# Kernel optimization log

Measured on AMD Instinct MI355X. Metric: run time of the kernel, lower is better.

Reference implementation:

```python
"""One layer of a hybrid autoregressive decoder trunk.

Layer (sandwich RMSNorm around every sub-layer, macaron half-step FFNs):
  x = x + 1/2 * PostNorm(SwiGLU_1(PreNorm(x)))
  x = x +       PostNorm(Mixer(PreNorm(x)))
  x = x + 1/2 * PostNorm(SwiGLU_2(PreNorm(x)))
Mixer = parallel head groups (Hymba style) behind ONE combined input projection:
  columns [0:512)     -> multi-scale causal pooling mixer (PoolFormer style), 4 channel groups,
                         trailing windows 2/4/8/16 via cumulative sums, minus the token,
                         per-group linear map, per-channel scale
  columns [512:1280)  -> sliding-window (128) GQA with per-head attention sinks (gpt-oss style),
                         8 query heads / 2 kv heads, head_dim 64, partial rotary (first 16 dims,
                         theta 500000), computed in banded 128-query blocks
  each group output is RMS-normalised, concatenated (1024 wide) and mapped by ONE output projection.
Inputs: x (BATCH, SEQ, D_MODEL) float32, positions (BATCH, SEQ) int32, per-layer weights stacked on a
leading DEPTH axis. Output: (BATCH, SEQ, D_MODEL).
"""
import jax, jax.numpy as jnp
from jax import lax

D_MODEL = 1024
BATCH = 4
SEQ = 8192
DEPTH = 1

POOL_WINDOWS = (2, 4, 8, 16)
POOL_WIDTH = D_MODEL // 2
POOL_GROUP = POOL_WIDTH // len(POOL_WINDOWS)
HEAD_DIM = 64
N_HEADS = (D_MODEL // 2) // HEAD_DIM
N_KV_HEADS = 2
ATTN_WIDTH = N_HEADS * HEAD_DIM
KV_WIDTH = N_KV_HEADS * HEAD_DIM
WINDOW = 128
BLOCK = 128
ROPE_THETA = 500000.0
ROT_DIM = HEAD_DIM // 4
MIX_WIDTH = POOL_WIDTH + ATTN_WIDTH
IN_WIDTH = POOL_WIDTH + ATTN_WIDTH + 2 * KV_WIDTH
D_FF = 2816
EPS = 1e-6
NEG_INF = -1e30


def rms_norm(x, g):
    xf = x.astype(jnp.float32)
    y = xf * lax.rsqrt(jnp.mean(xf * xf, axis=-1, keepdims=True) + EPS)
    return (y * g.astype(jnp.float32)).astype(x.dtype)


def swiglu(h, w_gu, w_down):
    gate, up = jnp.split(h @ w_gu, 2, axis=-1)
    return (jax.nn.silu(gate) * up) @ w_down


def pool_mix(u, w_pool, pool_scale):
    B, S, C = u.shape
    uf = u.astype(jnp.float32)
    cs = jnp.concatenate([jnp.zeros((B, 1, C), jnp.float32), jnp.cumsum(uf, axis=1)], axis=1)
    t = jnp.arange(S)
    outs = []
    for g, w in enumerate(POOL_WINDOWS):
        lo, hi = g * POOL_GROUP, (g + 1) * POOL_GROUP
        start = jnp.maximum(t + 1 - w, 0)
        cnt = (t + 1 - start).astype(jnp.float32)
        csg = cs[:, :, lo:hi]
        mean = (csg[:, 1:] - csg[:, start]) / cnt[None, :, None]
        outs.append(mean - uf[:, :, lo:hi])
    d = jnp.stack(outs, axis=2).astype(u.dtype)
    y = jnp.einsum('bsgc,gcd->bsgd', d, w_pool).reshape(B, S, POOL_WIDTH)
    return y * pool_scale


def apply_partial_rope(x, cos, sin):
    half = ROT_DIM // 2
    x1, x2 = x[..., :half], x[..., half:ROT_DIM]
    rot = jnp.concatenate([x1 * cos - x2 * sin, x2 * cos + x1 * sin], axis=-1)
    return jnp.concatenate([rot, x[..., ROT_DIM:]], axis=-1)


def swa_with_sinks(q, k, v, sinks):
    B, S = q.shape[0], q.shape[1]
    nb = S // BLOCK
    G = N_HEADS // N_KV_HEADS
    qb = q.reshape(B, nb, BLOCK, N_KV_HEADS, G, HEAD_DIM)
    pad = ((0, 0), (BLOCK, 0), (0, 0), (0, 0))
    kp = jnp.pad(k, pad).reshape(B, nb + 1, BLOCK, N_KV_HEADS, HEAD_DIM)
    vp = jnp.pad(v, pad).reshape(B, nb + 1, BLOCK, N_KV_HEADS, HEAD_DIM)
    kb = jnp.concatenate([kp[:, :-1], kp[:, 1:]], axis=2)
    vb = jnp.concatenate([vp[:, :-1], vp[:, 1:]], axis=2)
    s = jnp.einsum('bnqkgd,bnjkd->bnkgqj', qb, kb,
                   preferred_element_type=jnp.float32) * (HEAD_DIM ** -0.5)
    qi = jnp.arange(BLOCK)[:, None]
    kj = jnp.arange(2 * BLOCK)[None, :]
    diff = qi + BLOCK - kj
    band = (diff >= 0) & (diff < WINDOW)
    key_abs = jnp.arange(nb)[:, None] * BLOCK - BLOCK + kj
    valid = band[None] & (key_abs >= 0)[:, None, :]
    s = jnp.where(valid[None, :, None, None], s, NEG_INF)
    sink = jnp.broadcast_to(sinks.astype(jnp.float32).reshape(1, 1, N_KV_HEADS, G, 1, 1),
                            s.shape[:-1] + (1,))
    p = jax.nn.softmax(jnp.concatenate([s, sink], axis=-1), axis=-1)[..., :-1]
    o = jnp.einsum('bnkgqj,bnjkd->bnqkgd', p.astype(v.dtype), vb)
    return o.reshape(B, S, ATTN_WIDTH)


def token_mixer(h, cos, sin, w_in, w_pool, pool_scale, sinks, g_pool, g_attn, w_out):
    B, S, _ = h.shape
    z = h @ w_in
    u = z[..., :POOL_WIDTH]
    q = z[..., POOL_WIDTH:MIX_WIDTH].reshape(B, S, N_HEADS, HEAD_DIM)
    k = z[..., MIX_WIDTH:MIX_WIDTH + KV_WIDTH].reshape(B, S, N_KV_HEADS, HEAD_DIM)
    v = z[..., MIX_WIDTH + KV_WIDTH:].reshape(B, S, N_KV_HEADS, HEAD_DIM)
    pool_out = pool_mix(u, w_pool, pool_scale)
    q = apply_partial_rope(q, cos, sin)
    k = apply_partial_rope(k, cos, sin)
    attn_out = swa_with_sinks(q, k, v, sinks)
    y = jnp.concatenate([rms_norm(pool_out, g_pool), rms_norm(attn_out, g_attn)], axis=-1)
    return y @ w_out


def setup_inputs(seed: int = 0) -> dict:
    key = jax.random.key(seed)
    ks = jax.random.split(key, 24)
    f32 = jnp.float32

    def w(k, shape, fan_in):
        return jax.random.normal(k, shape, f32) * fan_in ** -0.5

    def gain(k, n):
        return 1.0 + 0.05 * jax.random.normal(k, (DEPTH, n), f32)

    x = jax.random.normal(ks[0], (BATCH, SEQ, D_MODEL), f32)
    offset = jax.random.randint(ks[1], (BATCH, 1), 0, 4096, jnp.int32)
    positions = offset + jnp.arange(SEQ, dtype=jnp.int32)[None, :]
    return {
        "x": x,
        "positions": positions,
        "ffn1_pre": gain(ks[2], D_MODEL),
        "ffn1_w_gu": w(ks[3], (DEPTH, D_MODEL, 2 * D_FF), D_MODEL),
        "ffn1_w_down": w(ks[4], (DEPTH, D_FF, D_MODEL), D_FF),
        "ffn1_post": gain(ks[5], D_MODEL),
        "mix_pre": gain(ks[6], D_MODEL),
        "w_in": w(ks[7], (DEPTH, D_MODEL, IN_WIDTH), D_MODEL),
        "w_pool": w(ks[8], (DEPTH, len(POOL_WINDOWS), POOL_GROUP, POOL_GROUP), POOL_GROUP),
        "pool_scale": 0.5 + 0.05 * jax.random.normal(ks[9], (DEPTH, POOL_WIDTH), f32),
        "sinks": 0.5 * jax.random.normal(ks[10], (DEPTH, N_HEADS), f32),
        "g_pool": gain(ks[11], POOL_WIDTH),
        "g_attn": gain(ks[12], ATTN_WIDTH),
        "w_out": w(ks[13], (DEPTH, MIX_WIDTH, D_MODEL), MIX_WIDTH),
        "mix_post": gain(ks[14], D_MODEL),
        "ffn2_pre": gain(ks[15], D_MODEL),
        "ffn2_w_gu": w(ks[16], (DEPTH, D_MODEL, 2 * D_FF), D_MODEL),
        "ffn2_w_down": w(ks[17], (DEPTH, D_FF, D_MODEL), D_FF),
        "ffn2_post": gain(ks[18], D_MODEL),
    }


def reference(x, positions, ffn1_pre, ffn1_w_gu, ffn1_w_down, ffn1_post,
              mix_pre, w_in, w_pool, pool_scale, sinks, g_pool, g_attn, w_out, mix_post,
              ffn2_pre, ffn2_w_gu, ffn2_w_down, ffn2_post):
    inv_freq = ROPE_THETA ** (-jnp.arange(0, ROT_DIM, 2, dtype=jnp.float32) / ROT_DIM)
    ang = positions.astype(jnp.float32)[..., None] * inv_freq
    cos = jnp.cos(ang)[:, :, None, :].astype(x.dtype)
    sin = jnp.sin(ang)[:, :, None, :].astype(x.dtype)
    for l in range(DEPTH):
        h = swiglu(rms_norm(x, ffn1_pre[l]), ffn1_w_gu[l], ffn1_w_down[l])
        x = x + 0.5 * rms_norm(h, ffn1_post[l])
        h = token_mixer(rms_norm(x, mix_pre[l]), cos, sin, w_in[l], w_pool[l], pool_scale[l],
                        sinks[l], g_pool[l], g_attn[l], w_out[l])
        x = x + rms_norm(h, mix_post[l])
        h = swiglu(rms_norm(x, ffn2_pre[l]), ffn2_w_gu[l], ffn2_w_down[l])
        x = x + 0.5 * rms_norm(h, ffn2_post[l])
    return x
```

## Files before the change

kernel.hip:

```cpp
#include <hip/hip_runtime.h>
#include <hip/hip_cooperative_groups.h>
#include <cstdio>
#include <cstdint>
namespace cg = cooperative_groups;
namespace pg8 {
#define PG8_LAS __attribute__((address_space(3)))
typedef unsigned short bf16_t;
typedef short bf16x8 __attribute__((ext_vector_type(8)));
typedef float f32x4 __attribute__((ext_vector_type(4)));
typedef unsigned u32x4 __attribute__((ext_vector_type(4)));
constexpr int BM = 256, BK = 64, HALF = 128, HTB = HALF * BK * 2  , STAGE_BYTES = 8 * HTB, NXCD = 8, WGM = 8;

__host__ __device__ __forceinline__ int lds_byte(int r, int c) { const int st = (r >> 4) * 2 + (c >> 5), rr = r & 15, cc = c & 31, ob = rr * 64 + cc * 2; return st * 1024 + (ob ^ (((ob >> 9) & 1) << 5)); }
__host__ __device__ __forceinline__ void stage_rc(int b, int& R, int& C) { const int st = b / 1024, sb = b % 1024, swz = sb ^ (((sb >> 9) & 1) << 5); R = (st >> 1) * 16 + swz / 64; C = (st & 1) * 32 + (swz % 64) / 2; }
__host__ __device__ __forceinline__ int perm32(int rho) { const int n = rho >> 4, i = rho & 15; return 8 * (i >> 2) + 4 * n + (i & 3); }

struct Unit { int pm, pn; };
struct Gemm { const bf16_t* A; const bf16_t* Bt; int M, N, K; };

struct StaticOrder {
    int nM, nN, nwg, G, c;
    __host__ __device__ void init(int M, int N, int G_, int c_) { nM = M / BM; nN = N / BM; nwg = nM * nN; G = G_; c = c_; }
    __host__ __device__ bool next(int i, Unit& u) const {
        const long L = (long)i * G + c; if (L >= nwg) return false;
// ... 177 lines not shown
            PG8_BAR; PG8_WAIT_L(0); PG8_MMA(0, 1, At, B1); PG8_BAR;
            PG8_LDA(At, 1, 1); PG8_STAGE(PG8_SA(1, 0), a3, voffA);
            PG8_BAR; PG8_WAIT_L(0); PG8_MMA(1, 0, At, B0); PG8_BAR; PG8_SCHED;
            PG8_STAGE(PG8_SB(1, 1), b3 + hstep, voffB);
            PG8_WAIT_V(6); PG8_BAR; PG8_MMA(1, 1, At, B1); PG8_BAR;
            }
        }
        if constexpr (ALIGN_EPI) { if (wr == 0) PG8_BAR; }
        if constexpr (!Epi::AFTER_DRAIN) { E(acc, cur, wr, wc, fr, fq); S.done(cur); }
        if (!has_next) break;
#pragma unroll
        for (int a = 0; a < 2; ++a)
#pragma unroll
            for (int b = 0; b < 2; ++b)
#pragma unroll
                for (int m = 0; m < 4; ++m)
#pragma unroll
                    for (int n = 0; n < 2; ++n) acc[a][b][m][n] = (f32x4){0.f, 0.f, 0.f, 0.f};
        cur = nxt; cA = nA; cB = nB; ++ui;
        if constexpr (ALIGN_EPI) { if (wr == 1) PG8_BAR; }
    }
    PG8_WAIT_V(0);
    if constexpr (!ALIGN_EPI) { if (wr == 0) PG8_BAR; }
    PG8_BAR;
    if constexpr (Epi::AFTER_DRAIN) { E.fused(acc, cur, wr, wc, fr, fq, lds, wid, lane); S.done(cur); }
#undef PG8_SA
#undef PG8_SB
#undef PG8_STAGE
#undef PG8_LDA
#undef PG8_LDB
#undef PG8_MMA
#undef PG8_WAIT_V
#undef PG8_WAIT_L
#undef PG8_BAR
#undef PG8_SCHED
}
}
constexpr int BATCH = 4, SEQ = 8192, D = 1024, M = BATCH * SEQ, FF = 2816, NGU = 2 * FF, NIN = 1280, NBLK = M / 128, NB_SEQ = SEQ / 128;
constexpr float EPS = 1e-6f;
constexpr float QSCALE = 0.125f * 1.4426950408889634f;
constexpr float LOG2E = 1.4426950408889634f;
constexpr int NWAVES = 8, NTHREADS = 512;
constexpr size_t MiB = 1u << 20;
constexpr size_t WS_WGU1 = 0, WS_WGU2 = 11 * MiB, WS_WD1 = 22 * MiB, WS_WD2 = 28 * MiB, WS_WIN = 34 * MiB, WS_WOUT = 37 * MiB, WS_WPOOL = 39 * MiB, WS_CS = 40 * MiB;
constexpr size_t WS_CTL = 46 * MiB, CTL_BYTES = 16384;
constexpr size_t WS_A = 48 * MiB, WS_HD = 112 * MiB, WS_H = 176 * MiB, WS_Z = 176 * MiB, WS_VT = 256 * MiB, WS_Y = 264 * MiB, WS_XR = 352 * MiB, WS_END = 416 * MiB;
static_assert((size_t)NGU * D * 2 <= 11 * MiB && (size_t)D * FF * 2 <= 6 * MiB && (size_t)NIN * D * 2 <= 3 * MiB && (size_t)M * 16 * 4 <= 8 * MiB, "ws map");
static_assert(WS_Z + (size_t)M * NIN * 2 <= WS_VT && WS_VT + (size_t)M * 128 * 2 <= WS_Y && WS_Y + (size_t)M * D * 2 <= WS_END && WS_H + (size_t)M * FF * 2 <= WS_XR && WS_XR + (size_t)M * D * 2 <= WS_END, "ws map 2");
constexpr int LDS_BYTES = 147456;
constexpr int KL_OFF = 0, KL_PITCH = 144, VL_OFF = 36864, VL_PITCH = 520, DL_OFF = 36864 + 33280, DL_PITCH = 272, SS_OFF = DL_OFF + 34816;
constexpr int UL_OFF = 0, UL_PITCH = 272, UL_ROWS = 143;
static_assert(UL_OFF + UL_ROWS * UL_PITCH <= DL_OFF, "U tile overlays K|V only");
static_assert(SS_OFF + 16 * 128 * 4 <= 131072, "mixer LDS");
constexpr int MISC_OFF = 131072 + 320;

#define LAS __attribute__((address_space(3)))
typedef unsigned short bf16;
typedef unsigned u32x4 __attribute__((ext_vector_type(4)));
typedef unsigned u32x2 __attribute__((ext_vector_type(2)));
typedef float f32x4 __attribute__((ext_vector_type(4)));
typedef float f32x16 __attribute__((ext_vector_type(16)));
typedef short bf16x8 __attribute__((ext_vector_type(8)));
using pg8::cvtpk;
__device__ __forceinline__ float bflo(unsigned w) { return __uint_as_float(w << 16); }
__device__ __forceinline__ float bfhi(unsigned w) { return __uint_as_float(w & 0xffff0000u); }
__device__ __forceinline__ float wave_sum(float v) {
#pragma unroll
    for (int o = 1; o < 64; o <<= 1) v += __shfl_xor(v, o);
    return v;
}
__device__ __forceinline__ float half_sum32(float v) {
#pragma unroll
    for (int o = 1; o < 32; o <<= 1) v += __shfl_xor(v, o);
    return v;
}
__device__ __forceinline__ int crow(int r, int hi) { return (r & 3) + 8 * (r >> 2) + 4 * hi; }

struct Args {
    const float* x; const int* pos;
    const float *ffn1_pre, *ffn1_wgu, *ffn1_wd, *ffn1_post, *mix_pre, *w_in, *w_pool, *pool_scale, *sinks, *g_pool, *g_attn, *w_out, *mix_post, *ffn2_pre, *ffn2_wgu, *ffn2_wd, *ffn2_post;
    float* out; unsigned char* ws; int ph_lo, ph_hi;
};

__device__ __forceinline__ int dest_row(int mode, int n) {
    if (mode == 1) { return n < FF ? ((n >> 7) * 256 + (n & 127)) : ((((n - FF) >> 7) * 256) + 128 + ((n - FF) & 127)); }
    if (mode == 2) { if (n >= 512 && n < 1152) { const int d = n & 63; const int p = (d >= 4 && d < 8) ? d + 4 : ((d >= 8 && d < 12) ? d - 4 : d); return (n - d) + p; } return n; }
    return n;
}
__device__ __forceinline__ void transpose_item(const float* W, int K, int N, bf16* WT, int mode, LAS float* scr, int item, int lane) {
    const int nblk = N / 32, kb = item / nblk, nb = item % nblk, k0 = 64 * kb, n0 = 32 * nb;
#pragma unroll 8
    for (int i = 0; i < 32; ++i) { const int kk = 2 * i + (lane >> 5); scr[kk * 33 + (lane & 31)] = W[(size_t)(k0 + kk) * N + n0 + (lane & 31)]; }
    asm volatile("s_waitcnt lgkmcnt(0)" ::: "memory");
    const int c = lane & 7;
#pragma unroll
    for (int j = 0; j < 4; ++j) { const int n = (lane >> 3) + 8 * j; const LAS float* s = scr + (8 * c) * 33 + n;
        u32x4 o; o.x = cvtpk(s[0 * 33], s[1 * 33]); o.y = cvtpk(s[2 * 33], s[3 * 33]); o.z = cvtpk(s[4 * 33], s[5 * 33]); o.w = cvtpk(s[6 * 33], s[7 * 33]);
        *(u32x4*)(WT + (size_t)dest_row(mode, n0 + n) * K + k0 + 8 * c) = o; }
    asm volatile("s_waitcnt lgkmcnt(0)" ::: "memory");
}
__device__ __forceinline__ void sincos_f(float a, float& sn, float& cn) {
    const double ad = (double)a; const double q = __builtin_rint(ad * 0.63661977236758134308);
    const float r = (float)__builtin_fma(-q, 1.57079632679489661923, ad); const int qi = ((int)q) & 3;
    const float z = r * r;
    const float s = r + r * z * (-1.6666654611e-1f + z * (8.3321608736e-3f + z * (-1.9515295891e-4f)));
    const float c = 1.0f - 0.5f * z + z * z * (4.166664568298827e-2f + z * (-1.388731625493765e-3f + z * 2.443315711809948e-5f));
    sn = (qi == 0) ? s : (qi == 1) ? c : (qi == 2) ? -s : -c;
// ... 65 lines not shown
};

__device__ __forceinline__ XcdBarrier xcd_barrier_post(unsigned* bar, volatile LAS unsigned* st) {
    XcdBarrier b; b.bar = bar; b.x = xb_xcc_id(); b.st = st;
    if (threadIdx.x == 0) (void)xb_add(&bar[XB_XCNT(b.x)], 1u);
    return b;
}
__device__ __forceinline__ void xcd_barrier_complete(unsigned* bar, unsigned x, unsigned& nloc, unsigned& nx) {
    const unsigned G = gridDim.x * gridDim.y * gridDim.z;
    unsigned sum, cnt, mine, sp = 0u;
    for (;;) {
        sum = 0u; cnt = 0u; mine = 0u;
#pragma unroll
        for (unsigned j = 0; j < 16; ++j) { const unsigned c = xb_ld(&bar[XB_XCNT(j)]); sum += c; cnt += (c > 0u) ? 1u : 0u; mine = (j == x) ? c : mine; }
        if (sum == G) break;
        __builtin_amdgcn_s_sleep(1);
        if ((++sp & 255u) == 0u) { if (xb_ld(&bar[XB_TMO])) break; if (sp > XB_SPIN_CAP) { atomicAdd(&bar[XB_TMO], 1u); break; } }
    }
    nloc = mine > 0u ? mine : 1u; nx = cnt > 0u ? cnt : 1u;
}

__device__ __forceinline__ void xcd_barrier(const XcdBarrier& b) {
    asm volatile("s_waitcnt vmcnt(0)" ::: "memory");
    __syncthreads();
    if (threadIdx.x == 0) {
        unsigned* bar = b.bar;
        __builtin_amdgcn_s_waitcnt(0);
        unsigned nloc = b.st[0], nx = b.st[1];
        if (nloc == 0u) { xcd_barrier_complete(bar, b.x, nloc, nx); b.st[0] = nloc; b.st[1] = nx; }
        const unsigned old = xb_add(&bar[XB_XSUB(b.x)], 1u);
        const unsigned gen = old / nloc;
        if (old + 1u == (gen + 1u) * nloc) {
            __builtin_amdgcn_fence(__ATOMIC_RELEASE, "agent");
            asm volatile("s_waitcnt vmcnt(0)" ::: "memory");
            const unsigned og = xb_add(&bar[XB_TOP], 1u);
            const unsigned tg = og / nx;
            if (og + 1u == (tg + 1u) * nx) xb_add(&bar[XB_TOPGEN], 1u);
            else XB_SPIN(xb_ld(&bar[XB_TOPGEN]) == tg, bar);
            __builtin_amdgcn_fence(__ATOMIC_ACQUIRE, "agent");
            xb_add(&bar[XB_XGEN(b.x)], 1u);
            asm volatile("s_waitcnt vmcnt(0)" ::: "memory");
        } else {
            XB_SPIN(xb_ld(&bar[XB_XGEN(b.x)]) == gen, bar);
            __builtin_amdgcn_fence(__ATOMIC_ACQUIRE, "agent");
            asm volatile("s_waitcnt vmcnt(0)" ::: "memory");
        }
    }
    __syncthreads();
}
#define MFMA32(a, b, c) __builtin_amdgcn_mfma_f32_32x32x16_bf16((a), (b), (c), 0, 0, 0)
__device__ __forceinline__ void load8(const bf16* p, float (&f)[8]) { const u32x4 w = *(const u32x4*)p;
    f[0] = bflo(w.x); f[1] = bfhi(w.x); f[2] = bflo(w.y); f[3] = bfhi(w.y); f[4] = bflo(w.z); f[5] = bfhi(w.z); f[6] = bflo(w.w); f[7] = bfhi(w.w); }

__device__ __forceinline__ void mixer_block(LAS unsigned char* lds, int blk, const bf16* Z, const bf16* Vt, const bf16* WpT, const float* pool_scale, const float* sinks,
                                            const float* g_pool, const float* g_attn, bf16* Y, int tid, int wid, int lane) {
    const int b = blk / NB_SEQ, n = blk % NB_SEQ;
    const int r32 = lane & 31, hi = lane >> 5, rg = wid & 3, ch = wid >> 2;
    LAS float* SS = (LAS float*)(lds + SS_OFF);
    const size_t rowbase = (size_t)blk * 128;
    u32x4 pre[5];
#define POOL_LOAD(gg) do { _Pragma("unroll") for (int k = 0; k < 5; ++k) { const int i = tid + NTHREADS * k, jr = i >> 4, c = i & 15; pre[k] = (u32x4){0u, 0u, 0u, 0u}; \
        if (jr < UL_ROWS && n * 128 + jr - 15 >= 0) pre[k] = *(const u32x4*)(Z + (ptrdiff_t)((ptrdiff_t)rowbase + jr - 15) * NIN + (gg) * 128 + c * 8); } } while (0)
    POOL_LOAD(0);
#pragma unroll 1
    for (int g = 0; g < 4; ++g) {
        const int w = 2 << g;
#pragma unroll
        for (int k = 0; k < 5; ++k) { const int i = tid + NTHREADS * k, jr = i >> 4, c = i & 15; if (jr < UL_ROWS) *(LAS u32x4*)(lds + UL_OFF + jr * UL_PITCH + c * 16) = pre[k]; }
        __syncthreads();
        if (g < 3) POOL_LOAD(g + 1);
        {
            const int c8 = tid & 15, t0 = (tid >> 4) * 4;
            const LAS unsigned char* ub = lds + UL_OFF + 15 * UL_PITCH + c8 * 16;
            float s[8], uv[8];
#pragma unroll
            for (int i = 0; i < 8; ++i) s[i] = 0.f;
#define LDU(row) do { const u32x4 w_ = *(const LAS u32x4*)(ub + (row) * UL_PITCH); uv[0] = bflo(w_.x); uv[1] = bfhi(w_.x); uv[2] = bflo(w_.y); uv[3] = bfhi(w_.y); uv[4] = bflo(w_.z); uv[5] = bfhi(w_.z); uv[6] = bflo(w_.w); uv[7] = bfhi(w_.w); } while (0)
            for (int j = t0 - w + 1; j < t0; ++j) { LDU(j);
#pragma unroll
                for (int i = 0; i < 8; ++i) s[i] += uv[i]; }
#pragma unroll
            for (int tt = 0; tt < 4; ++tt) { const int t = t0 + tt;
                LDU(t);
#pragma unroll
                for (int i = 0; i < 8; ++i) s[i] += uv[i];
                const int sp = n * 128 + t; const int cnt = (sp + 1 < w) ? sp + 1 : w; const float inv = 1.0f / (float)cnt;
                u32x4 o; o.x = cvtpk(s[0] * inv - uv[0], s[1] * inv - uv[1]); o.y = cvtpk(s[2] * inv - uv[2], s[3] * inv - uv[3]);
                o.z = cvtpk(s[4] * inv - uv[4], s[5] * inv - uv[5]); o.w = cvtpk(s[6] * inv - uv[6], s[7] * inv - uv[7]);
                *(LAS u32x4*)(lds + DL_OFF + t * DL_PITCH + c8 * 16) = o;
                LDU(t - w + 1);
#pragma unroll
                for (int i = 0; i < 8; ++i) s[i] -= uv[i]; }
#undef LDU
        }
        __syncthreads();
        {
            f32x16 a0, a1;
#pragma unroll
            for (int i = 0; i < 16; ++i) { a0[i] = 0.f; a1[i] = 0.f; }
            const bf16* wp = WpT + (size_t)g * 16384 + (size_t)(64 * ch + r32) * 128 + 8 * hi;
#pragma unroll
            for (int ks = 0; ks < 8; ++ks) {
                const bf16x8 A = *(const LAS bf16x8*)(lds + DL_OFF + (32 * rg + r32) * DL_PITCH + (16 * ks + 8 * hi) * 2);
                const bf16x8 B0 = *(const bf16x8*)(wp + 16 * ks), B1 = *(const bf16x8*)(wp + 32 * 128 + 16 * ks);
                a0 = MFMA32(A, B0, a0); a1 = MFMA32(A, B1, a1);
            }
            const int c0 = g * 128 + 64 * ch + r32;
            const float ps0 = pool_scale[c0], ps1 = pool_scale[c0 + 32];
            bf16* ybase = Y + (rowbase + 32 * rg + 4 * hi) * D + c0; asm volatile("" : "+v"(ybase));
            LAS float* ssb = SS + (g * 2 + ch) * 128 + 32 * rg + 4 * hi;
#pragma unroll
            for (int r = 0; r < 16; ++r) { const int ro = (r & 3) + 8 * (r >> 2); const float v0 = a0[r] * ps0, v1 = a1[r] * ps1;
                const float q = half_sum32(v0 * v0 + v1 * v1);
                if (r32 == 0) ssb[ro] = q;
                bf16* yp = ybase + ro * D; yp[0] = (bf16)(cvtpk(v0, 0.f) & 0xffffu); yp[32] = (bf16)(cvtpk(v1, 0.f) & 0xffffu); }
        }
    }
#undef POOL_LOAD
#pragma unroll 1
    for (int kh = 0; kh < 2; ++kh) {
        const bf16* qp = Z + (rowbase + 32 * rg + r32) * NIN + 512 + (kh * 4 + 2 * ch) * 64 + 8 * hi;
        bf16x8 qr[4];
#pragma unroll
        for (int d0 = 0; d0 < 4; ++d0) qr[d0] = *(const bf16x8*)(qp + 16 * d0);
#pragma unroll
        for (int i = tid; i < 2048; i += NTHREADS) {
            const int key = i >> 3, c = i & 7; const bool valid = (n > 0) || (key >= 128);
            u32x4 v = (u32x4){0u, 0u, 0u, 0u};
            if (valid) v = *(const u32x4*)(Z + (rowbase + key - 128) * NIN + 1024 + kh * 64 + c * 8);
            *(LAS u32x4*)(lds + KL_OFF + key * KL_PITCH + c * 16) = v;
        }
#pragma unroll
        for (int i = tid; i < 2048; i += NTHREADS) {
            const int d = i >> 5, c = i & 31; const bool valid = (n > 0) || (c >= 16);
            u32x4 v = (u32x4){0u, 0u, 0u, 0u};
            if (valid) v = *(const u32x4*)(Vt + ((size_t)((b * 2 + kh) * 64 + d)) * SEQ + n * 128 - 128 + c * 8);
            LAS u32x2* dst = (LAS u32x2*)(lds + VL_OFF + d * VL_PITCH + c * 16);
            dst[0] = (u32x2){v.x, v.y}; dst[1] = (u32x2){v.z, v.w};
        }
        __syncthreads();
#pragma unroll 1
        for (int gi = 0; gi < 2; ++gi) {
            const int h = kh * 4 + 2 * ch + gi;
            f32x16 S[5];
#pragma unroll
            for (int t = 0; t < 5; ++t) {
#pragma unroll
                for (int i = 0; i < 16; ++i) S[t][i] = 0.f;
#pragma unroll
                for (int d0 = 0; d0 < 4; ++d0) { const bf16x8 kf = *(const LAS bf16x8*)(lds + KL_OFF + (32 * (rg + t) + r32) * KL_PITCH + (16 * d0 + 8 * hi) * 2);
                    S[t] = MFMA32(kf, qr[d0], S[t]); }
                if (t & 1) __builtin_amdgcn_sched_barrier(0);
            }
            if (gi == 0) {
#pragma unroll
                for (int d0 = 0; d0 < 4; ++d0) qr[d0] = *(const bf16x8*)(qp + 64 + 16 * d0);
            }
            const float sinkl = sinks[h] * LOG2E;
            float mx = sinkl;
#pragma unroll
            for (int t = 0; t < 5; ++t)
#pragma unroll
                for (int r = 0; r < 16; ++r) {
                    const bool tv = (n > 0) || (rg + t >= 4);
                    const bool valid = (t == 0) ? (tv && (crow(r, hi) > r32)) : (t == 4) ? (crow(r, hi) <= r32) : tv;
                    const float sv = valid ? S[t][r] : -1e30f; S[t][r] = sv; mx = fmaxf(mx, sv); }
            mx = fmaxf(mx, __shfl_xor(mx, 32));
            float sum = 0.f;
#pragma unroll
            for (int t = 0; t < 5; ++t)
#pragma unroll
                for (int r = 0; r < 16; ++r) { const float p = __builtin_amdgcn_exp2f(S[t][r] - mx); S[t][r] = p; sum += p; }
            sum += __shfl_xor(sum, 32);
            sum += __builtin_amdgcn_exp2f(sinkl - mx);
            const float linv = 1.0f / sum;
            f32x16 o0, o1;
#pragma unroll
            for (int i = 0; i < 16; ++i) { o0[i] = 0.f; o1[i] = 0.f; }
#pragma unroll
            for (int t = 0; t < 5; ++t)
#pragma unroll
                for (int s = 0; s < 2; ++s) {
                    u32x4 pw; pw.x = cvtpk(S[t][8 * s + 0], S[t][8 * s + 1]); pw.y = cvtpk(S[t][8 * s + 2], S[t][8 * s + 3]); pw.z = cvtpk(S[t][8 * s + 4], S[t][8 * s + 5]); pw.w = cvtpk(S[t][8 * s + 6], S[t][8 * s + 7]);
                    const bf16x8 pa = __builtin_bit_cast(bf16x8, pw);
                    const int keyb = 32 * (rg + t) + 16 * s + 4 * hi;
                    const LAS unsigned char* vb = lds + VL_OFF + r32 * VL_PITCH + keyb * 2;
                    const u32x2 l0 = *(const LAS u32x2*)(vb), h0 = *(const LAS u32x2*)(vb + 16);
                    const u32x2 l1 = *(const LAS u32x2*)(vb + 32 * VL_PITCH), h1 = *(const LAS u32x2*)(vb + 32 * VL_PITCH + 16);
                    const bf16x8 v0 = __builtin_bit_cast(bf16x8, ((u32x4){l0.x, l0.y, h0.x, h0.y})), v1 = __builtin_bit_cast(bf16x8, ((u32x4){l1.x, l1.y, h1.x, h1.y}));
                    o0 = MFMA32(pa, v0, o0); o1 = MFMA32(pa, v1, o1);
                    if (s == 1) __builtin_amdgcn_sched_barrier(0);
                }
            bf16* ybase = Y + (rowbase + 32 * rg + 4 * hi) * D + 512 + h * 64 + r32; asm volatile("" : "+v"(ybase));
            LAS float* ssb = SS + (8 + h) * 128 + 32 * rg + 4 * hi;
#pragma unroll
            for (int r = 0; r < 16; ++r) { const int ro = (r & 3) + 8 * (r >> 2); const float li = __shfl(linv, ro + 4 * hi);
                const float v0 = o0[r] * li, v1 = o1[r] * li;
                const float q = half_sum32(v0 * v0 + v1 * v1);
                if (r32 == 0) ssb[ro] = q;
                bf16* yp = ybase + ro * D; yp[0] = (bf16)(cvtpk(v0, 0.f) & 0xffffu); yp[32] = (bf16)(cvtpk(v1, 0.f) & 0xffffu); }
        }
        __syncthreads();
    }
#pragma unroll 4
    for (int i = tid; i < 128 * 128; i += NTHREADS) {
        const int row = i >> 7, c = i & 127, col = c * 8, half = col >> 9;
        float ss = 0.f;
#pragma unroll
        for (int k = 0; k < 8; ++k) ss += SS[(half * 8 + k) * 128 + row];
        const float rs = 1.0f / sqrtf(ss * (1.0f / 512.0f) + EPS);
        const float* gp = (half ? g_attn : g_pool) + (col & 511);
        const f32x4 g0 = *(const f32x4*)gp, g1 = *(const f32x4*)(gp + 4);
        bf16* yp = Y + (rowbase + row) * D + col; float f[8]; load8(yp, f);
        u32x4 o; o.x = cvtpk(f[0] * rs * g0.x, f[1] * rs * g0.y); o.y = cvtpk(f[2] * rs * g0.z, f[3] * rs * g0.w); o.z = cvtpk(f[4] * rs * g1.x, f[5] * rs * g1.y); o.w = cvtpk(f[6] * rs * g1.z, f[7] * rs * g1.w);
        *(u32x4*)yp = o;
    }
    __syncthreads();
}
__global__ void __launch_bounds__(NTHREADS, 2) hybrid_fwd(Args args) {
    extern __shared__ __attribute__((aligned(16))) unsigned char lds_raw[];
    LAS unsigned char* lds = (LAS unsigned char*)lds_raw;
    cg::grid_group grid = cg::this_grid();
    const int tid = threadIdx.x, lane = tid & 63, wid = __builtin_amdgcn_readfirstlane(tid >> 6);
    const int G = gridDim.x, bx = blockIdx.x;
    const int vcu = (G % 8 == 0) ? (bx % 8) * (G / 8) + bx / 8 : bx;
    const int gw = vcu * NWAVES + wid, NGW = G * NWAVES;
    unsigned char* ws = args.ws;
    bf16 *Wgu1 = (bf16*)(ws + WS_WGU1), *Wgu2 = (bf16*)(ws + WS_WGU2), *Wd1 = (bf16*)(ws + WS_WD1), *Wd2 = (bf16*)(ws + WS_WD2), *Win = (bf16*)(ws + WS_WIN), *Wout = (bf16*)(ws + WS_WOUT), *WpT = (bf16*)(ws + WS_WPOOL);
    float* CS = (float*)(ws + WS_CS);
    bf16 *A = (bf16*)(ws + WS_A), *HD = (bf16*)(ws + WS_HD), *H = (bf16*)(ws + WS_H), *Z = (bf16*)(ws + WS_Z), *Vt = (bf16*)(ws + WS_VT), *Y = (bf16*)(ws + WS_Y), *XR = (bf16*)(ws + WS_XR);
    const int lo = args.ph_lo, hi = args.ph_hi;
#define IN(k) (lo <= (k) && (k) < hi)
#define SEAM(k) do { if (IN(k) && IN((k) + 1)) { if ((k) == 0) grid.sync(); else xcd_barrier(bar); } } while (0)
    if (tid < 32) ((LAS unsigned*)(lds + MISC_OFF))[tid] = 0u;
    __syncthreads();
    XcdBarrier bar; bar.bar = (unsigned*)(ws + WS_CTL); bar.x = 0; bar.st = nullptr;
    if (hi - lo > 1) bar = xcd_barrier_post((unsigned*)(ws + WS_CTL), (volatile LAS unsigned*)(lds + MISC_OFF) + 8);

    if (IN(0)) {
        LAS float* scr = (LAS float*)(lds + wid * 16384);
        constexpr int I_GU = (D / 64) * (NGU / 32), I_DN = (FF / 64) * (D / 32), I_IN = (D / 64) * (NIN / 32), I_OUT = (D / 64) * (D / 32), I_PL = 4 * 2 * 4;
        constexpr int NITEMS = 2 * I_GU + 2 * I_DN + I_IN + I_OUT + I_PL;
        for (int it = gw; it < NITEMS; it += NGW) {
            int r = it;
            if (r < I_GU) { transpose_item(args.ffn1_wgu, D, NGU, Wgu1, 1, scr, r, lane); continue; } r -= I_GU;
            if (r < I_GU) { transpose_item(args.ffn2_wgu, D, NGU, Wgu2, 1, scr, r, lane); continue; } r -= I_GU;
            if (r < I_DN) { transpose_item(args.ffn1_wd, FF, D, Wd1, 0, scr, r, lane); continue; } r -= I_DN;
            if (r < I_DN) { transpose_item(args.ffn2_wd, FF, D, Wd2, 0, scr, r, lane); continue; } r -= I_DN;
            if (r < I_IN) { transpose_item(args.w_in, D, NIN, Win, 2, scr, r, lane); continue; } r -= I_IN;
            if (r < I_OUT) { transpose_item(args.w_out, D, D, Wout, 0, scr, r, lane); continue; } r -= I_OUT;
            { const int g = r >> 3; transpose_item(args.w_pool + (size_t)g * 16384, 128, 128, WpT + (size_t)g * 16384, 0, scr, r & 7, lane); }
        }
        for (int idx = vcu * NTHREADS + tid; idx < M * 8; idx += G * NTHREADS) {
            const int row = idx >> 3, i = idx & 7; const float ang = (float)args.pos[row] * inv_freq(i);
            float sn, cn; sincos_f(ang, sn, cn); CS[(size_t)row * 16 + i] = cn; CS[(size_t)row * 16 + 8 + i] = sn;
        }
        prenorm_rows(args.x, args.ffn1_pre, A, gw, NGW, lane);
    }
    SEAM(0);
    if (IN(1)) {
        pg8::Gemm g{A, Wgu1, M, NGU, D}; pg8::StaticOrder S; S.init(M, NGU, G, bx); pg8::EpiSwiGLU E{H, FF};
        pg8::gemm_phase<pg8::EpiSwiGLU, pg8::StaticOrder, true, true>(lds, g, S, E);
    }
    SEAM(1);
    if (IN(2)) {
        pg8::Gemm g{H, Wd1, M, D, FF}; pg8::StaticOrder S; S.init(M, D, G, bx); pg8::EpiBf16<0> E{HD, D, nullptr, 0, 0, 1.f};
        pg8::gemm_phase<pg8::EpiBf16<0>, pg8::StaticOrder, true, true>(lds, g, S, E);
    }
    SEAM(2);
// ... 66 lines not shown
```

Measured before the change: 1.433 ms.

## Keep mixer outputs in registers and write normalized Y once via LDS staging

The mixer block used to write unnormalized pool and attention outputs to global Y with scattered 2-byte stores, then reread Y to apply the group RMS norm and gains and wrote it again. Now each wave keeps its packed outputs in registers. Once the per-row sum-of-squares table is ready, it applies the scale and gain and stages each 32x64 tile through a per-wave LDS buffer so it can be written as coalesced 16-byte stores. The loops are split into templated, fully unrolled helpers. This removes a full global read-modify-write of Y and the uncoalesced stores, at the cost of 64 extra live registers per thread and 33 KB more LDS, which may hurt occupancy or cause spills.

```diff
diff --git a/kernel.hip b/kernel.hip
--- a/kernel.hip
+++ b/kernel.hip
@@ -253,7 +253,9 @@
 constexpr int UL_OFF = 0, UL_PITCH = 272, UL_ROWS = 143;
 static_assert(UL_OFF + UL_ROWS * UL_PITCH <= DL_OFF, "U tile overlays K|V only");
 static_assert(SS_OFF + 16 * 128 * 4 <= 131072, "mixer LDS");
-constexpr int MISC_OFF = 131072 + 320;
+constexpr int RS_OFF = SS_OFF + 16 * 128 * 4, STG_OFF = RS_OFF + 1024;
+constexpr int MISC_OFF = STG_OFF + 32768;
+static_assert(MISC_OFF >= 131072 && MISC_OFF + 128 <= LDS_BYTES && STG_OFF % 16 == 0, "LDS map");
 
 #define LAS __attribute__((address_space(3)))
 typedef unsigned short bf16;
@@ -425,169 +427,199 @@
 __device__ __forceinline__ void load8(const bf16* p, float (&f)[8]) { const u32x4 w = *(const u32x4*)p;
     f[0] = bflo(w.x); f[1] = bfhi(w.x); f[2] = bflo(w.y); f[3] = bfhi(w.y); f[4] = bflo(w.z); f[5] = bfhi(w.z); f[6] = bflo(w.w); f[7] = bfhi(w.w); }
 
+#define OPAQUE_V(x) asm volatile("" : "+v"(x))
+#define OPAQUE_S(x) asm volatile("" : "+s"(x))
+struct MixCtx { LAS unsigned char* lds; const bf16* Z; const bf16* Vt; const bf16* WpT; const float* pool_scale; const float* sinks; bf16* Y; size_t rowbase; int b, n, tid, lane, r32, hi, rg, ch; };
+
+__device__ __forceinline__ void pool_load(const MixCtx& c, int g, u32x4 (&pre)[5]) {
+#pragma unroll
+    for (int k = 0; k < 5; ++k) { const int i = c.tid + NTHREADS * k, jr = i >> 4, cc = i & 15; pre[k] = (u32x4){0u, 0u, 0u, 0u};
+        if (jr < UL_ROWS && c.n * 128 + jr - 15 >= 0) pre[k] = *(const u32x4*)(c.Z + (ptrdiff_t)((ptrdiff_t)c.rowbase + jr - 15) * NIN + g * 128 + cc * 8); }
+}
+template <int G> __device__ __forceinline__ void pool_group(const MixCtx& c, u32x4 (&pre)[5], unsigned (&kp)[16]) {
+    constexpr int w = 2 << G;
+    LAS unsigned char* lds = c.lds; int tid = c.tid, lane_ = c.lane, wid_ = c.rg + 4 * c.ch; OPAQUE_V(tid); OPAQUE_V(lane_); OPAQUE_S(wid_);
+    const int r32 = lane_ & 31, hi = lane_ >> 5, rg = wid_ & 3, ch = wid_ >> 2;
+#pragma unroll
+    for (int k = 0; k < 5; ++k) { const int i = tid + NTHREADS * k, jr = i >> 4, cc = i & 15; if (jr < UL_ROWS) *(LAS u32x4*)(lds + UL_OFF + jr * UL_PITCH + cc * 16) = pre[k]; }
+    __syncthreads();
+    if (G < 3) pool_load(c, G + 1, pre);
+    {
+        const int c8 = tid & 15, t0 = (tid >> 4) * 4;
+        const LAS unsigned char* ub = lds + UL_OFF + (15 + t0) * UL_PITCH + c8 * 16;
+        float s[8], uv[8];
+#pragma unroll
+        for (int i = 0; i < 8; ++i) s[i] = 0.f;
+#define LDU(row) do { const u32x4 w_ = *(const LAS u32x4*)(ub + (row) * UL_PITCH); uv[0] = bflo(w_.x); uv[1] = bfhi(w_.x); uv[2] = bflo(w_.y); uv[3] = bfhi(w_.y); uv[4] = bflo(w_.z); uv[5] = bfhi(w_.z); uv[6] = bflo(w_.w); uv[7] = bfhi(w_.w); } while (0)
+#pragma unroll
+        for (int j = 1 - w; j < 0; ++j) { LDU(j);
+#pragma unroll
+            for (int i = 0; i < 8; ++i) s[i] += uv[i]; }
+#pragma unroll
+        for (int tt = 0; tt < 4; ++tt) { const int t = t0 + tt;
+            LDU(tt);
+#pragma unroll
+            for (int i = 0; i < 8; ++i) s[i] += uv[i];
+            const int sp = c.n * 128 + t; const int cnt = (sp + 1 < w) ? sp + 1 : w; const float inv = 1.0f / (float)cnt;
+            u32x4 o; o.x = cvtpk(s[0] * inv - uv[0], s[1] * inv - uv[1]); o.y = cvtpk(s[2] * inv - uv[2], s[3] * inv - uv[3]);
+            o.z = cvtpk(s[4] * inv - uv[4], s[5] * inv - uv[5]); o.w = cvtpk(s[6] * inv - uv[6], s[7] * inv - uv[7]);
+            *(LAS u32x4*)(lds + DL_OFF + t * DL_PITCH + c8 * 16) = o;
+            LDU(tt - w + 1);
+#pragma unroll
+            for (int i = 0; i < 8; ++i) s[i] -= uv[i]; }
+#undef LDU
+    }
+    __syncthreads();
+    {
+        f32x16 a0, a1;
+#pragma unroll
+        for (int i = 0; i < 16; ++i) { a0[i] = 0.f; a1[i] = 0.f; }
+        const bf16* wp = c.WpT + (size_t)G * 16384 + (size_t)(64 * ch + r32) * 128 + 8 * hi;
+#pragma unroll
+        for (int ks = 0; ks < 8; ++ks) {
+            const bf16x8 A = *(const LAS bf16x8*)(lds + DL_OFF + (32 * rg + r32) * DL_PITCH + (16 * ks + 8 * hi) * 2);
+            const bf16x8 B0 = *(const bf16x8*)(wp + 16 * ks), B1 = *(const bf16x8*)(wp + 32 * 128 + 16 * ks);
+            a0 = MFMA32(A, B0, a0); a1 = MFMA32(A, B1, a1);
+        }
+        const int c0 = G * 128 + 64 * ch + r32;
+        const float ps0 = c.pool_scale[c0], ps1 = c.pool_scale[c0 + 32];
+        LAS float* ssb = (LAS float*)(lds + SS_OFF) + (G * 2 + ch) * 128 + 32 * rg + 4 * hi;
+#pragma unroll
+        for (int r = 0; r < 16; ++r) { const int ro = (r & 3) + 8 * (r >> 2); const float v0 = a0[r] * ps0, v1 = a1[r] * ps1;
+            const float q = half_sum32(v0 * v0 + v1 * v1);
+            if (r32 == 0) ssb[ro] = q;
+            kp[r] = cvtpk(v0, v1); }
+    }
+}
+template <int KH, int GI> __device__ __forceinline__ void att_item(const MixCtx& c, bf16x8 (&qr)[4], const bf16* qp, unsigned (&kp)[16]) {
+    LAS unsigned char* lds = c.lds; int lane_ = c.lane, wid_ = c.rg + 4 * c.ch; OPAQUE_V(lane_); OPAQUE_S(wid_);
+    const int r32 = lane_ & 31, hi = lane_ >> 5, rg = wid_ & 3, ch = wid_ >> 2, n = c.n;
+    const int h = KH * 4 + 2 * ch + GI;
+    f32x16 S[5];
+#pragma unroll
+    for (int t = 0; t < 5; ++t) {
+#pragma unroll
+        for (int i = 0; i < 16; ++i) S[t][i] = 0.f;
+#pragma unroll
+        for (int d0 = 0; d0 < 4; ++d0) { const bf16x8 kf = *(const LAS bf16x8*)(lds + KL_OFF + (32 * (rg + t) + r32) * KL_PITCH + (16 * d0 + 8 * hi) * 2);
+            S[t] = MFMA32(kf, qr[d0], S[t]); }
+        if (t & 1) __builtin_amdgcn_sched_barrier(0);
+    }
+    if (GI == 0) {
+#pragma unroll
+        for (int d0 = 0; d0 < 4; ++d0) qr[d0] = *(const bf16x8*)(qp + 64 + 16 * d0);
+    }
+    const float sinkl = c.sinks[h] * LOG2E;
+    float mx = sinkl;
+#pragma unroll
+    for (int t = 0; t < 5; ++t)
+#pragma unroll
+        for (int r = 0; r < 16; ++r) {
+            const bool tv = (n > 0) || (rg + t >= 4);
+            const bool valid = (t == 0) ? (tv && (crow(r, hi) > r32)) : (t == 4) ? (crow(r, hi) <= r32) : tv;
+            const float sv = valid ? S[t][r] : -1e30f; S[t][r] = sv; mx = fmaxf(mx, sv); }
+    mx = fmaxf(mx, __shfl_xor(mx, 32));
+    float sum = 0.f;
+#pragma unroll
+    for (int t = 0; t < 5; ++t)
+#pragma unroll
+        for (int r = 0; r < 16; ++r) { const float p = __builtin_amdgcn_exp2f(S[t][r] - mx); S[t][r] = p; sum += p; }
+    sum += __shfl_xor(sum, 32);
+    sum += __builtin_amdgcn_exp2f(sinkl - mx);
+    const float linv = 1.0f / sum;
+    f32x16 o0, o1;
+#pragma unroll
+    for (int i = 0; i < 16; ++i) { o0[i] = 0.f; o1[i] = 0.f; }
+#pragma unroll
+    for (int t = 0; t < 5; ++t)
+#pragma unroll
+        for (int s = 0; s < 2; ++s) {
+            u32x4 pw; pw.x = cvtpk(S[t][8 * s + 0], S[t][8 * s + 1]); pw.y = cvtpk(S[t][8 * s + 2], S[t][8 * s + 3]); pw.z = cvtpk(S[t][8 * s + 4], S[t][8 * s + 5]); pw.w = cvtpk(S[t][8 * s + 6], S[t][8 * s + 7]);
+            const bf16x8 pa = __builtin_bit_cast(bf16x8, pw);
+            const int keyb = 32 * (rg + t) + 16 * s + 4 * hi;
+            const LAS unsigned char* vb = lds + VL_OFF + r32 * VL_PITCH + keyb * 2;
+            const u32x2 l0 = *(const LAS u32x2*)(vb), h0 = *(const LAS u32x2*)(vb + 16);
+            const u32x2 l1 = *(const LAS u32x2*)(vb + 32 * VL_PITCH), h1 = *(const LAS u32x2*)(vb + 32 * VL_PITCH + 16);
+            const bf16x8 v0 = __builtin_bit_cast(bf16x8, ((u32x4){l0.x, l0.y, h0.x, h0.y})), v1 = __builtin_bit_cast(bf16x8, ((u32x4){l1.x, l1.y, h1.x, h1.y}));
+            o0 = MFMA32(pa, v0, o0); o1 = MFMA32(pa, v1, o1);
+            if (s == 1) __builtin_amdgcn_sched_barrier(0);
+        }
+    LAS float* ssb = (LAS float*)(lds + SS_OFF) + (8 + h) * 128 + 32 * rg + 4 * hi;
+#pragma unroll
+    for (int r = 0; r < 16; ++r) { const int ro = (r & 3) + 8 * (r >> 2); const float li = __shfl(linv, ro + 4 * hi);
+        const float v0 = o0[r] * li, v1 = o1[r] * li;
+        const float q = half_sum32(v0 * v0 + v1 * v1);
+        if (r32 == 0) ssb[ro] = q;
+        kp[r] = cvtpk(v0, v1); }
+}
+template <int KH> __device__ __forceinline__ void att_kvhead(const MixCtx& c, unsigned (&kpA)[16], unsigned (&kpB)[16]) {
+    LAS unsigned char* lds = c.lds; int tid = c.tid; OPAQUE_V(tid); const int n = c.n;
+    const bf16* qp = c.Z + (c.rowbase + 32 * c.rg + c.r32) * NIN + 512 + (KH * 4 + 2 * c.ch) * 64 + 8 * c.hi;
+    bf16x8 qr[4];
+#pragma unroll
+    for (int d0 = 0; d0 < 4; ++d0) qr[d0] = *(const bf16x8*)(qp + 16 * d0);
+#pragma unroll
+    for (int k = 0; k < 4; ++k) {
+        const int i = tid + NTHREADS * k, key = i >> 3, cc = i & 7; const bool valid = (n > 0) || (key >= 128);
+        u32x4 v = (u32x4){0u, 0u, 0u, 0u};
+        if (valid) v = *(const u32x4*)(c.Z + (c.rowbase + key - 128) * NIN + 1024 + KH * 64 + cc * 8);
+        *(LAS u32x4*)(lds + KL_OFF + key * KL_PITCH + cc * 16) = v;
+    }
+#pragma unroll
+    for (int k = 0; k < 4; ++k) {
+        const int i = tid + NTHREADS * k, d = i >> 5, cc = i & 31; const bool valid = (n > 0) || (cc >= 16);
+        u32x4 v = (u32x4){0u, 0u, 0u, 0u};
+        if (valid) v = *(const u32x4*)(c.Vt + ((size_t)((c.b * 2 + KH) * 64 + d)) * SEQ + n * 128 - 128 + cc * 8);
+        LAS u32x2* dst = (LAS u32x2*)(lds + VL_OFF + d * VL_PITCH + cc * 16);
+        dst[0] = (u32x2){v.x, v.y}; dst[1] = (u32x2){v.z, v.w};
+    }
+    __syncthreads();
+    att_item<KH, 0>(c, qr, qp, kpA);
+    att_item<KH, 1>(c, qr, qp, kpB);
+    __syncthreads();
+}
+__device__ __forceinline__ void finalize_item(const MixCtx& c, const unsigned (&kp)[16], const float* gptr, int colbase, int wid) {
+    LAS bf16* stg = (LAS bf16*)(c.lds + STG_OFF) + wid * 2048; const LAS float* RS = (const LAS float*)(c.lds + RS_OFF);
+    int lane = c.lane; OPAQUE_V(lane); const int r32 = lane & 31, hi = lane >> 5, rg = c.rg;
+    const float g0 = gptr[r32], g1 = gptr[32 + r32];
+#pragma unroll
+    for (int r = 0; r < 16; ++r) { const int ro = (r & 3) + 8 * (r >> 2) + 4 * hi; const float rs = RS[32 * rg + ro];
+        stg[ro * 64 + r32] = (bf16)(cvtpk(bflo(kp[r]) * rs * g0, 0.f) & 0xffffu); stg[ro * 64 + 32 + r32] = (bf16)(cvtpk(bfhi(kp[r]) * rs * g1, 0.f) & 0xffffu); }
+    asm volatile("s_waitcnt lgkmcnt(0)" ::: "memory");
+    bf16* yb = c.Y + (c.rowbase + 32 * rg + (lane >> 3)) * D + colbase + (lane & 7) * 8; asm volatile("" : "+v"(yb));
+#pragma unroll
+    for (int i = 0; i < 4; ++i) { const u32x4 v = *(const LAS u32x4*)(stg + (i * 8 + (lane >> 3)) * 64 + (lane & 7) * 8); *(u32x4*)(yb + (size_t)i * 8 * D) = v; }
+    asm volatile("s_waitcnt lgkmcnt(0)" ::: "memory");
+}
+__device__ __forceinline__ void row_scale_table(LAS unsigned char* lds, int tid, int slot0) {
+    if (tid < 128) { const LAS float* SS = (const LAS float*)(lds + SS_OFF); float ss = 0.f;
+#pragma unroll
+        for (int k = 0; k < 8; ++k) ss += SS[(slot0 + k) * 128 + tid];
+        ((LAS float*)(lds + RS_OFF))[tid] = 1.0f / sqrtf(ss * (1.0f / 512.0f) + EPS); }
+}
 __device__ __forceinline__ void mixer_block(LAS unsigned char* lds, int blk, const bf16* Z, const bf16* Vt, const bf16* WpT, const float* pool_scale, const float* sinks,
                                             const float* g_pool, const float* g_attn, bf16* Y, int tid, int wid, int lane) {
-    const int b = blk / NB_SEQ, n = blk % NB_SEQ;
-    const int r32 = lane & 31, hi = lane >> 5, rg = wid & 3, ch = wid >> 2;
-    LAS float* SS = (LAS float*)(lds + SS_OFF);
-    const size_t rowbase = (size_t)blk * 128;
-    u32x4 pre[5];
-#define POOL_LOAD(gg) do { _Pragma("unroll") for (int k = 0; k < 5; ++k) { const int i = tid + NTHREADS * k, jr = i >> 4, c = i & 15; pre[k] = (u32x4){0u, 0u, 0u, 0u}; \
-        if (jr < UL_ROWS && n * 128 + jr - 15 >= 0) pre[k] = *(const u32x4*)(Z + (ptrdiff_t)((ptrdiff_t)rowbase + jr - 15) * NIN + (gg) * 128 + c * 8); } } while (0)
-    POOL_LOAD(0);
-#pragma unroll 1
-    for (int g = 0; g < 4; ++g) {
-        const int w = 2 << g;
-#pragma unroll
-        for (int k = 0; k < 5; ++k) { const int i = tid + NTHREADS * k, jr = i >> 4, c = i & 15; if (jr < UL_ROWS) *(LAS u32x4*)(lds + UL_OFF + jr * UL_PITCH + c * 16) = pre[k]; }
-        __syncthreads();
-        if (g < 3) POOL_LOAD(g + 1);
-        {
-            const int c8 = tid & 15, t0 = (tid >> 4) * 4;
-            const LAS unsigned char* ub = lds + UL_OFF + 15 * UL_PITCH + c8 * 16;
-            float s[8], uv[8];
-#pragma unroll
-            for (int i = 0; i < 8; ++i) s[i] = 0.f;
-#define LDU(row) do { const u32x4 w_ = *(const LAS u32x4*)(ub + (row) * UL_PITCH); uv[0] = bflo(w_.x); uv[1] = bfhi(w_.x); uv[2] = bflo(w_.y); uv[3] = bfhi(w_.y); uv[4] = bflo(w_.z); uv[5] = bfhi(w_.z); uv[6] = bflo(w_.w); uv[7] = bfhi(w_.w); } while (0)
-            for (int j = t0 - w + 1; j < t0; ++j) { LDU(j);
-#pragma unroll
-                for (int i = 0; i < 8; ++i) s[i] += uv[i]; }
-#pragma unroll
-            for (int tt = 0; tt < 4; ++tt) { const int t = t0 + tt;
-                LDU(t);
-#pragma unroll
-                for (int i = 0; i < 8; ++i) s[i] += uv[i];
-                const int sp = n * 128 + t; const int cnt = (sp + 1 < w) ? sp + 1 : w; const float inv = 1.0f / (float)cnt;
-                u32x4 o; o.x = cvtpk(s[0] * inv - uv[0], s[1] * inv - uv[1]); o.y = cvtpk(s[2] * inv - uv[2], s[3] * inv - uv[3]);
-                o.z = cvtpk(s[4] * inv - uv[4], s[5] * inv - uv[5]); o.w = cvtpk(s[6] * inv - uv[6], s[7] * inv - uv[7]);
-                *(LAS u32x4*)(lds + DL_OFF + t * DL_PITCH + c8 * 16) = o;
-                LDU(t - w + 1);
-#pragma unroll
-                for (int i = 0; i < 8; ++i) s[i] -= uv[i]; }
-#undef LDU
-        }
-        __syncthreads();
-        {
-            f32x16 a0, a1;
-#pragma unroll
-            for (int i = 0; i < 16; ++i) { a0[i] = 0.f; a1[i] = 0.f; }
-            const bf16* wp = WpT + (size_t)g * 16384 + (size_t)(64 * ch + r32) * 128 + 8 * hi;
-#pragma unroll
-            for (int ks = 0; ks < 8; ++ks) {
-                const bf16x8 A = *(const LAS bf16x8*)(lds + DL_OFF + (32 * rg + r32) * DL_PITCH + (16 * ks + 8 * hi) * 2);
-                const bf16x8 B0 = *(const bf16x8*)(wp + 16 * ks), B1 = *(const bf16x8*)(wp + 32 * 128 + 16 * ks);
-                a0 = MFMA32(A, B0, a0); a1 = MFMA32(A, B1, a1);
-            }
-            const int c0 = g * 128 + 64 * ch + r32;
-            const float ps0 = pool_scale[c0], ps1 = pool_scale[c0 + 32];
-            bf16* ybase = Y + (rowbase + 32 * rg + 4 * hi) * D + c0; asm volatile("" : "+v"(ybase));
-            LAS float* ssb = SS + (g * 2 + ch) * 128 + 32 * rg + 4 * hi;
-#pragma unroll
-            for (int r = 0; r < 16; ++r) { const int ro = (r & 3) + 8 * (r >> 2); const float v0 = a0[r] * ps0, v1 = a1[r] * ps1;
-                const float q = half_sum32(v0 * v0 + v1 * v1);
-                if (r32 == 0) ssb[ro] = q;
-                bf16* yp = ybase + ro * D; yp[0] = (bf16)(cvtpk(v0, 0.f) & 0xffffu); yp[32] = (bf16)(cvtpk(v1, 0.f) & 0xffffu); }
-        }
-    }
-#undef POOL_LOAD
-#pragma unroll 1
-    for (int kh = 0; kh < 2; ++kh) {
-        const bf16* qp = Z + (rowbase + 32 * rg + r32) * NIN + 512 + (kh * 4 + 2 * ch) * 64 + 8 * hi;
-        bf16x8 qr[4];
-#pragma unroll
-        for (int d0 = 0; d0 < 4; ++d0) qr[d0] = *(const bf16x8*)(qp + 16 * d0);
-#pragma unroll
-        for (int i = tid; i < 2048; i += NTHREADS) {
-            const int key = i >> 3, c = i & 7; const bool valid = (n > 0) || (key >= 128);
-            u32x4 v = (u32x4){0u, 0u, 0u, 0u};
-            if (valid) v = *(const u32x4*)(Z + (rowbase + key - 128) * NIN + 1024 + kh * 64 + c * 8);
-            *(LAS u32x4*)(lds + KL_OFF + key * KL_PITCH + c * 16) = v;
-        }
-#pragma unroll
-        for (int i = tid; i < 2048; i += NTHREADS) {
-            const int d = i >> 5, c = i & 31; const bool valid = (n > 0) || (c >= 16);
-            u32x4 v = (u32x4){0u, 0u, 0u, 0u};
-            if (valid) v = *(const u32x4*)(Vt + ((size_t)((b * 2 + kh) * 64 + d)) * SEQ + n * 128 - 128 + c * 8);
-            LAS u32x2* dst = (LAS u32x2*)(lds + VL_OFF + d * VL_PITCH + c * 16);
-            dst[0] = (u32x2){v.x, v.y}; dst[1] = (u32x2){v.z, v.w};
-        }
-        __syncthreads();
-#pragma unroll 1
-        for (int gi = 0; gi < 2; ++gi) {
-            const int h = kh * 4 + 2 * ch + gi;
-            f32x16 S[5];
-#pragma unroll
-            for (int t = 0; t < 5; ++t) {
-#pragma unroll
-                for (int i = 0; i < 16; ++i) S[t][i] = 0.f;
-#pragma unroll
-                for (int d0 = 0; d0 < 4; ++d0) { const bf16x8 kf = *(const LAS bf16x8*)(lds + KL_OFF + (32 * (rg + t) + r32) * KL_PITCH + (16 * d0 + 8 * hi) * 2);
-                    S[t] = MFMA32(kf, qr[d0], S[t]); }
-                if (t & 1) __builtin_amdgcn_sched_barrier(0);
-            }
-            if (gi == 0) {
-#pragma unroll
-                for (int d0 = 0; d0 < 4; ++d0) qr[d0] = *(const bf16x8*)(qp + 64 + 16 * d0);
-            }
-            const float sinkl = sinks[h] * LOG2E;
-            float mx = sinkl;
-#pragma unroll
-            for (int t = 0; t < 5; ++t)
-#pragma unroll
-                for (int r = 0; r < 16; ++r) {
-                    const bool tv = (n > 0) || (rg + t >= 4);
-                    const bool valid = (t == 0) ? (tv && (crow(r, hi) > r32)) : (t == 4) ? (crow(r, hi) <= r32) : tv;
-                    const float sv = valid ? S[t][r] : -1e30f; S[t][r] = sv; mx = fmaxf(mx, sv); }
-            mx = fmaxf(mx, __shfl_xor(mx, 32));
-            float sum = 0.f;
-#pragma unroll
-            for (int t = 0; t < 5; ++t)
-#pragma unroll
-                for (int r = 0; r < 16; ++r) { const float p = __builtin_amdgcn_exp2f(S[t][r] - mx); S[t][r] = p; sum += p; }
-            sum += __shfl_xor(sum, 32);
-            sum += __builtin_amdgcn_exp2f(sinkl - mx);
-            const float linv = 1.0f / sum;
-            f32x16 o0, o1;
-#pragma unroll
-            for (int i = 0; i < 16; ++i) { o0[i] = 0.f; o1[i] = 0.f; }
-#pragma unroll
-            for (int t = 0; t < 5; ++t)
-#pragma unroll
-                for (int s = 0; s < 2; ++s) {
-                    u32x4 pw; pw.x = cvtpk(S[t][8 * s + 0], S[t][8 * s + 1]); pw.y = cvtpk(S[t][8 * s + 2], S[t][8 * s + 3]); pw.z = cvtpk(S[t][8 * s + 4], S[t][8 * s + 5]); pw.w = cvtpk(S[t][8 * s + 6], S[t][8 * s + 7]);
-                    const bf16x8 pa = __builtin_bit_cast(bf16x8, pw);
-                    const int keyb = 32 * (rg + t) + 16 * s + 4 * hi;
-                    const LAS unsigned char* vb = lds + VL_OFF + r32 * VL_PITCH + keyb * 2;
-                    const u32x2 l0 = *(const LAS u32x2*)(vb), h0 = *(const LAS u32x2*)(vb + 16);
-                    const u32x2 l1 = *(const LAS u32x2*)(vb + 32 * VL_PITCH), h1 = *(const LAS u32x2*)(vb + 32 * VL_PITCH + 16);
-                    const bf16x8 v0 = __builtin_bit_cast(bf16x8, ((u32x4){l0.x, l0.y, h0.x, h0.y})), v1 = __builtin_bit_cast(bf16x8, ((u32x4){l1.x, l1.y, h1.x, h1.y}));
-                    o0 = MFMA32(pa, v0, o0); o1 = MFMA32(pa, v1, o1);
-                    if (s == 1) __builtin_amdgcn_sched_barrier(0);
-                }
-            bf16* ybase = Y + (rowbase + 32 * rg + 4 * hi) * D + 512 + h * 64 + r32; asm volatile("" : "+v"(ybase));
-            LAS float* ssb = SS + (8 + h) * 128 + 32 * rg + 4 * hi;
-#pragma unroll
-            for (int r = 0; r < 16; ++r) { const int ro = (r & 3) + 8 * (r >> 2); const float li = __shfl(linv, ro + 4 * hi);
-                const float v0 = o0[r] * li, v1 = o1[r] * li;
-                const float q = half_sum32(v0 * v0 + v1 * v1);
-                if (r32 == 0) ssb[ro] = q;
-                bf16* yp = ybase + ro * D; yp[0] = (bf16)(cvtpk(v0, 0.f) & 0xffffu); yp[32] = (bf16)(cvtpk(v1, 0.f) & 0xffffu); }
-        }
-        __syncthreads();
-    }
-#pragma unroll 4
-    for (int i = tid; i < 128 * 128; i += NTHREADS) {
-        const int row = i >> 7, c = i & 127, col = c * 8, half = col >> 9;
-        float ss = 0.f;
-#pragma unroll
-        for (int k = 0; k < 8; ++k) ss += SS[(half * 8 + k) * 128 + row];
-        const float rs = 1.0f / sqrtf(ss * (1.0f / 512.0f) + EPS);
-        const float* gp = (half ? g_attn : g_pool) + (col & 511);
-        const f32x4 g0 = *(const f32x4*)gp, g1 = *(const f32x4*)(gp + 4);
-        bf16* yp = Y + (rowbase + row) * D + col; float f[8]; load8(yp, f);
-        u32x4 o; o.x = cvtpk(f[0] * rs * g0.x, f[1] * rs * g0.y); o.y = cvtpk(f[2] * rs * g0.z, f[3] * rs * g0.w); o.z = cvtpk(f[4] * rs * g1.x, f[5] * rs * g1.y); o.w = cvtpk(f[6] * rs * g1.z, f[7] * rs * g1.w);
-        *(u32x4*)yp = o;
-    }
+    OPAQUE_V(tid); OPAQUE_V(lane); OPAQUE_S(wid);
+    MixCtx c; c.lds = lds; c.Z = Z; c.Vt = Vt; c.WpT = WpT; c.pool_scale = pool_scale; c.sinks = sinks; c.Y = Y; c.rowbase = (size_t)blk * 128;
+    c.b = blk / NB_SEQ; c.n = blk % NB_SEQ; c.tid = tid; c.lane = lane; c.r32 = lane & 31; c.hi = lane >> 5; c.rg = wid & 3; c.ch = wid >> 2;
+    unsigned k0[16], k1[16], k2[16], k3[16];
+    {
+        u32x4 pre[5];
+        pool_load(c, 0, pre);
+        pool_group<0>(c, pre, k0); pool_group<1>(c, pre, k1); pool_group<2>(c, pre, k2); pool_group<3>(c, pre, k3);
+    }
+    __syncthreads();
+    row_scale_table(lds, tid, 0);
+    __syncthreads();
+    { const int cb = 64 * c.ch;
+      finalize_item(c, k0, g_pool + cb, cb, wid); finalize_item(c, k1, g_pool + 128 + cb, 128 + cb, wid); finalize_item(c, k2, g_pool + 256 + cb, 256 + cb, wid); finalize_item(c, k3, g_pool + 384 + cb, 384 + cb, wid); }
+    att_kvhead<0>(c, k0, k1);
+    att_kvhead<1>(c, k2, k3);
+    row_scale_table(lds, tid, 8);
+    __syncthreads();
+    { const int h0 = 2 * c.ch;
+      finalize_item(c, k0, g_attn + h0 * 64, 512 + h0 * 64, wid); finalize_item(c, k1, g_attn + (h0 + 1) * 64, 512 + (h0 + 1) * 64, wid);
+      finalize_item(c, k2, g_attn + (h0 + 4) * 64, 512 + (h0 + 4) * 64, wid); finalize_item(c, k3, g_attn + (h0 + 5) * 64, 512 + (h0 + 5) * 64, wid); }
     __syncthreads();
 }
 __global__ void __launch_bounds__(NTHREADS, 2) hybrid_fwd(Args args) {
```

Result: no change. 1.416 ms (-1.2%).
